# Performance work log

Measured on AMD Instinct MI355X. Metric: run time of the kernel, lower is better.

## Reference

```python
"""Hybrid decoder layer: parallel head groups of multi-head latent attention (MLA,
DeepSeek-V3 style, decoupled rotary key) and forgetting attention (FoX), both
widened Mamba-block style with a SiLU gate path, one combined input projection,
one output projection, sandwich RMSNorm around the single mixer sub-layer.

Inputs:
  x          (BATCH, SEQ, D_MODEL) float32   residual stream
  positions  (BATCH, SEQ) int32              token positions (rotary in MLA heads)
  per-layer parameters stacked on a leading DEPTH axis.
Output:
  (BATCH, SEQ, D_MODEL)
"""
import jax, jax.numpy as jnp
from jax import lax
import numpy as np

D_MODEL = 2048
BATCH = 4
SEQ = 4096
DEPTH = 1

Q_BLOCK = 128
HEAD_WIDTH = 128
MLA_HEADS = (D_MODEL // 2) // HEAD_WIDTH
MLA_NOPE_DIM = 128
MLA_ROPE_DIM = 64
MLA_V_DIM = 128
MLA_QK_DIM = MLA_NOPE_DIM + MLA_ROPE_DIM
MLA_Q_RANK = 768
MLA_KV_RANK = 512
MLA_WIDTH = MLA_HEADS * MLA_V_DIM
FOX_HEADS = (D_MODEL // 2) // HEAD_WIDTH
FOX_HEAD_DIM = HEAD_WIDTH
FOX_WIDTH = FOX_HEADS * FOX_HEAD_DIM
D_MIX = MLA_WIDTH + FOX_WIDTH
ROPE_THETA = 10000.0
NORM_EPS = 1e-6
IN_SPLITS = (MLA_Q_RANK, MLA_KV_RANK, MLA_ROPE_DIM, MLA_WIDTH,
             FOX_WIDTH, FOX_WIDTH, FOX_WIDTH, FOX_HEADS, FOX_WIDTH)
D_IN = (MLA_Q_RANK + MLA_KV_RANK + MLA_ROPE_DIM + MLA_WIDTH
        + 4 * FOX_WIDTH + FOX_HEADS)


def _rms_norm(x, g):
    xf = x.astype(jnp.float32)
    y = xf * lax.rsqrt(jnp.mean(xf * xf, axis=-1, keepdims=True) + NORM_EPS)
    return (y * g.astype(jnp.float32)).astype(x.dtype)


def _rope_angles(positions, dim):
    inv_freq = ROPE_THETA ** (-jnp.arange(0, dim, 2, dtype=jnp.float32) / dim)
    ang = positions.astype(jnp.float32)[..., None] * inv_freq
    return jnp.cos(ang), jnp.sin(ang)


def _apply_rope(x, cos, sin):
    xf = x.astype(jnp.float32)
    half = xf.shape[-1] // 2
    x1, x2 = xf[..., :half], xf[..., half:]
    out = jnp.concatenate([x1 * cos - x2 * sin, x2 * cos + x1 * sin], axis=-1)
    return out.astype(x.dtype)


def _causal_block_sweep(score_fn, v):
    """Causal softmax attention over 128-query blocks.
    score_fn(start) -> float32 logits (B, H, Q_BLOCK, S); v: (B, S, H, dv).
    Returns (B, S, H*dv)."""
    b, seq = v.shape[0], v.shape[1]
    n_blocks = seq // Q_BLOCK
    key_pos = jnp.arange(seq)

    def one_block(i):
        start = i * Q_BLOCK
        logits = score_fn(start)
        q_pos = start + jnp.arange(Q_BLOCK)
        logits = jnp.where(key_pos[None, :] <= q_pos[:, None], logits, -jnp.inf)
        p = jax.nn.softmax(logits, axis=-1).astype(v.dtype)
        return jnp.einsum('bhqs,bshd->bqhd', p, v)

    out = lax.map(one_block, jnp.arange(n_blocks))
    return out.transpose(1, 0, 2, 3, 4).reshape(b, seq, -1)


def _mla_branch(q_lat, kv_lat, k_rope_raw, g_q, w_uq, g_kv, w_ukv, cos, sin):
    b, s, _ = q_lat.shape
    q = (_rms_norm(q_lat, g_q) @ w_uq).reshape(b, s, MLA_HEADS, MLA_QK_DIM)
    q_nope = q[..., :MLA_NOPE_DIM]
    q_rope = _apply_rope(q[..., MLA_NOPE_DIM:], cos[:, :, None, :], sin[:, :, None, :])
    kv = (_rms_norm(kv_lat, g_kv) @ w_ukv).reshape(b, s, MLA_HEADS, MLA_NOPE_DIM + MLA_V_DIM)
    k_nope, v = kv[..., :MLA_NOPE_DIM], kv[..., MLA_NOPE_DIM:]
    k_rope = _apply_rope(k_rope_raw, cos, sin)
    scale = MLA_QK_DIM ** -0.5

    def score(start):
        qn = lax.dynamic_slice_in_dim(q_nope, start, Q_BLOCK, axis=1)
        qr = lax.dynamic_slice_in_dim(q_rope, start, Q_BLOCK, axis=1)
        s_nope = jnp.einsum('bqhd,bshd->bhqs', qn, k_nope, preferred_element_type=jnp.float32)
        s_rope = jnp.einsum('bqhr,bsr->bhqs', qr, k_rope, preferred_element_type=jnp.float32)
        return (s_nope + s_rope) * scale

    return _causal_block_sweep(score, v)


def _fox_branch(q, k, v, f_logit, b_forget):
    b, s, _ = q.shape
    q = q.reshape(b, s, FOX_HEADS, FOX_HEAD_DIM)
    k = k.reshape(b, s, FOX_HEADS, FOX_HEAD_DIM)
    v = v.reshape(b, s, FOX_HEADS, FOX_HEAD_DIM)
    log_f = jax.nn.log_sigmoid(f_logit.astype(jnp.float32) + b_forget.astype(jnp.float32))
    c = jnp.cumsum(log_f, axis=1).transpose(0, 2, 1)
    scale = FOX_HEAD_DIM ** -0.5

    def score(start):
        qb = lax.dynamic_slice_in_dim(q, start, Q_BLOCK, axis=1)
        cq = lax.dynamic_slice_in_dim(c, start, Q_BLOCK, axis=2)
        logits = jnp.einsum('bqhd,bshd->bhqs', qb, k, preferred_element_type=jnp.float32) * scale
        return logits + cq[:, :, :, None] - c[:, :, None, :]

    return _causal_block_sweep(score, v)


def _hybrid_layer(x, cos, sin, g_pre, w_in, g_q, w_uq, g_kv, w_ukv, b_forget, w_out, g_post):
    h = _rms_norm(x, g_pre)
    proj = h @ w_in
    split_points = np.cumsum(IN_SPLITS)[:-1].tolist()
    (q_lat, kv_lat, k_rope_raw, gate_mla,
     fq, fk, fv, f_logit, gate_fox) = jnp.split(proj, split_points, axis=-1)
    o_mla = _mla_branch(q_lat, kv_lat, k_rope_raw, g_q, w_uq, g_kv, w_ukv, cos, sin) * jax.nn.silu(gate_mla)
    o_fox = _fox_branch(fq, fk, fv, f_logit, b_forget) * jax.nn.silu(gate_fox)
    o = jnp.concatenate([o_mla, o_fox], axis=-1) @ w_out
    return x + _rms_norm(o, g_post)


def setup_inputs(seed: int = 0) -> dict:
    key = jax.random.key(seed)
    ks = jax.random.split(key, 12)
    f32 = jnp.float32
    x = jax.random.normal(ks[0], (BATCH, SEQ, D_MODEL), f32)
    offsets = jax.random.randint(ks[1], (BATCH, 1), 0, 1024, dtype=jnp.int32)
    positions = jnp.arange(SEQ, dtype=jnp.int32)[None, :] + offsets
    g_pre = 1.0 + 0.02 * jax.random.normal(ks[2], (DEPTH, D_MODEL), f32)
    w_in = jax.random.normal(ks[3], (DEPTH, D_MODEL, D_IN), f32) * D_MODEL ** -0.5
    g_q_latent = 1.0 + 0.02 * jax.random.normal(ks[4], (DEPTH, MLA_Q_RANK), f32)
    w_uq = jax.random.normal(ks[5], (DEPTH, MLA_Q_RANK, MLA_HEADS * MLA_QK_DIM), f32) * MLA_Q_RANK ** -0.5
    g_kv_latent = 1.0 + 0.02 * jax.random.normal(ks[6], (DEPTH, MLA_KV_RANK), f32)
    w_ukv = jax.random.normal(ks[7], (DEPTH, MLA_KV_RANK, MLA_HEADS * (MLA_NOPE_DIM + MLA_V_DIM)), f32) * MLA_KV_RANK ** -0.5
    b_forget = 3.0 + 0.1 * jax.random.normal(ks[8], (DEPTH, FOX_HEADS), f32)
    w_out = jax.random.normal(ks[9], (DEPTH, D_MIX, D_MODEL), f32) * D_MIX ** -0.5
    g_post = 1.0 + 0.02 * jax.random.normal(ks[10], (DEPTH, D_MODEL), f32)
    return {"x": x, "positions": positions, "g_pre": g_pre, "w_in": w_in,
            "g_q_latent": g_q_latent, "w_uq": w_uq, "g_kv_latent": g_kv_latent,
            "w_ukv": w_ukv, "b_forget": b_forget, "w_out": w_out, "g_post": g_post}


def reference(x, positions, g_pre, w_in, g_q_latent, w_uq, g_kv_latent, w_ukv, b_forget, w_out, g_post):
    cos, sin = _rope_angles(positions, MLA_ROPE_DIM)
    for l in range(DEPTH):
        x = _hybrid_layer(x, cos, sin, g_pre[l], w_in[l], g_q_latent[l], w_uq[l],
                          g_kv_latent[l], w_ukv[l], b_forget[l], w_out[l], g_post[l])
    return x
```

## Files before the change

kernel.hip:

```cpp
#include <hip/hip_runtime.h>
#include <hip/hip_cooperative_groups.h>
#include <cstdio>
#include <cstdint>
namespace cg = cooperative_groups;

#ifndef PROBE_REP0
#define PROBE_REP0 1
#endif
#ifndef PROBE_REP1
#define PROBE_REP1 1
#endif
#ifndef PROBE_REP2
#define PROBE_REP2 1
#endif
#ifndef PROBE_REP3
#define PROBE_REP3 1
#endif
#ifndef PROBE_REP4
#define PROBE_REP4 1
#endif
#ifndef PROBE_REP5
#define PROBE_REP5 1
#endif
#ifndef PROBE_DUP
// ... 158 lines not shown
typedef unsigned u32x2 __attribute__((ext_vector_type(2)));
typedef short bf16x8 __attribute__((ext_vector_type(8)));
typedef short s16x4 __attribute__((ext_vector_type(4)));
typedef float f32x16 __attribute__((ext_vector_type(16)));
#define LAS __attribute__((address_space(3)))

constexpr int BATCH = 4, SEQ = 4096, DM = 2048, M = BATCH * SEQ;
constexpr int NH = 8, QKD = 192, QRANK = 768, KVRANK = 512, DIN = 6472;
constexpr int NIN_PAD = 6656;
constexpr float EPS = 1e-6f;
constexpr float LOG2E = 1.4426950408889634f;
constexpr float C2M = 0.07216878364870322f * LOG2E;
constexpr float C2F = 0.08838834764831845f * LOG2E;

constexpr size_t MiB = 1u << 20;
constexpr size_t WS_RSTDX = 0, WS_PARTQ = 1 * MiB, WS_PARTKV = 2 * MiB, WS_PARTY = 3 * MiB, WS_FLOG = 5 * MiB, WS_CF = 6 * MiB, WS_COS = 7 * MiB, WS_SIN = 9 * MiB;
constexpr size_t WS_CTL = 11 * MiB, CTL_BYTES = 16384;
constexpr size_t WS_WIN = 16 * MiB, WS_WUQ = 42 * MiB, WS_WUKV = 45 * MiB, WS_WOUT = 47 * MiB;
constexpr size_t WS_XB = 56 * MiB, WS_O = 56 * MiB;
constexpr size_t WS_QLAT = 120 * MiB, WS_KVLAT = 144 * MiB, WS_G = 160 * MiB;
constexpr size_t WS_QF = 224 * MiB, WS_Y = 224 * MiB, WS_KF = 256 * MiB, WS_VF = 288 * MiB;
constexpr size_t WS_QM = 320 * MiB, WS_KM = 368 * MiB, WS_VM = 416 * MiB, WS_END = 448 * MiB;

constexpr int LDS_BYTES = 147456;

__device__ __forceinline__ unsigned f2bf(float f) { unsigned u = __builtin_bit_cast(unsigned, f); return (u + 0x7fffu + ((u >> 16) & 1u)) >> 16; }
__device__ __forceinline__ unsigned pk2(float lo, float hi) { return pg8::cvt_pk_bf16(lo, hi); }
__device__ __forceinline__ float bflo(unsigned w) { return __builtin_bit_cast(float, w << 16); }
__device__ __forceinline__ float bfhi(unsigned w) { return __builtin_bit_cast(float, w & 0xffff0000u); }
__device__ __forceinline__ float wave_sum(float v) {
#pragma unroll
    for (int o = 1; o < 64; o <<= 1) v += __shfl_xor(v, o);
    return v;
}
__device__ __forceinline__ float silu_f(float v) { return v * __builtin_amdgcn_rcpf(1.f + __builtin_amdgcn_exp2f(-v * LOG2E)); }
__device__ __forceinline__ u32x4 pack8f(f32x4 a, f32x4 b) { u32x4 w; w.x = pk2(a[0], a[1]); w.y = pk2(a[2], a[3]); w.z = pk2(b[0], b[1]); w.w = pk2(b[2], b[3]); return w; }

typedef pg8::f32x4 af4;
struct EpiIn {
    static constexpr bool PERM = true, AFTER_DRAIN = false;
    const float* rstd_x; bf16 *qlat, *kvlat, *G, *Qf, *Kf, *Vf, *Km; float *flog, *partq, *partkv; const float *cosT, *sinT;
    __device__ __forceinline__ void operator()(const af4 (&acc)[2][2][4][2], const pg8::Unit& u, int wr, int wc, int fr, int fq) const {
        const int pn = u.pn; const int row0 = u.pm * 256 + wr * 64 + fr;
        if (pn == 25) {
            if (wc == 0) {
#pragma unroll
                for (int ai = 0; ai < 2; ++ai)
#pragma unroll
                    for (int m = 0; m < 4; ++m) { const int row = row0 + ai * 128 + m * 16; const float rs = rstd_x[row];
                        f32x4 o1[2], o2[2];
#pragma unroll
                        for (int n = 0; n < 2; ++n) { const f32x4 c = *(const f32x4*)(cosT + (size_t)row * 32 + 8 * fq + 4 * n), s = *(const f32x4*)(sinT + (size_t)row * 32 + 8 * fq + 4 * n);
// ... 74 lines not shown
                *(u32x4*)(Vm + (size_t)row * 1024 + pn * 128 + wc * 32 + 8 * fq) = pack8f(acc[ai][1][m][0] * rs, acc[ai][1][m][1] * rs); }
    }
};
struct EpiOut {
    static constexpr bool PERM = true, AFTER_DRAIN = false;
    bf16* Y; float* party;
    __device__ __forceinline__ void operator()(const af4 (&acc)[2][2][4][2], const pg8::Unit& u, int wr, int wc, int fr, int fq) const {
        const int pn = u.pn; const int row0 = u.pm * 256 + wr * 64 + fr; const int col0 = pn * 256 + wc * 32 + 8 * fq;
#pragma unroll
        for (int ai = 0; ai < 2; ++ai)
#pragma unroll
            for (int m = 0; m < 4; ++m) { const int row = row0 + ai * 128 + m * 16; float ss = 0.f;
#pragma unroll
                for (int bj = 0; bj < 2; ++bj) { const f32x4 v0 = acc[ai][bj][m][0], v1 = acc[ai][bj][m][1];
                    ss += (v0[0] * v0[0] + v0[1] * v0[1]) + (v0[2] * v0[2] + v0[3] * v0[3]) + (v1[0] * v1[0] + v1[1] * v1[1]) + (v1[2] * v1[2] + v1[3] * v1[3]);
                    *(u32x4*)(Y + (size_t)row * 2048 + col0 + bj * 128) = pack8f(v0, v1); }
                ss += __shfl_xor(ss, 16); ss += __shfl_xor(ss, 32); if (fq == 0) party[(size_t)row * 32 + pn * 4 + wc] = ss; }
    }
};

namespace att {
constexpr int KVBLK = 64, QBLK = 32, QB = 256;
constexpr int SHM_K = 24576, SHM_V = 16384;
constexpr int OFF_K = 0, OFF_V = 2 * SHM_K, OFF_CK = OFF_V + 2 * SHM_V, OFF_WS = OFF_CK + 512, OFF_QP = OFF_WS + 2048;
constexpr float THR = 8.f;
#define KSWZ(row, colB) ((row) * 256 + ((colB) ^ (((row) & 7) << 4)))
#define SBAR() __builtin_amdgcn_sched_barrier(0)
__device__ __forceinline__ int v_st(int k, int c) { const int kk = (k & ~0xC) | ((k & 4) << 1) | ((k & 8) >> 1); return ((kk >> 3) * 4 + (c >> 5)) * 512 + ((kk & 7) * 32 + (c & 31)) * 2; }
__device__ __forceinline__ int v_rd_base(int lane) { return ((lane & 3) << 3) | (((lane >> 2) & 3) << 6) | (((lane >> 4) & 1) << 5) | (((lane >> 5) & 1) << 8); }
constexpr int v_rd_off(int d0, int ks, int half) { return d0 * 512 + ks * 4096 + half * 2048; }
__device__ __forceinline__ int crow(int r, int hi) { return (r & 3) + 8 * (r >> 2) + 4 * hi; }
__device__ __forceinline__ unsigned cvtpk(float lo, float hi) { unsigned r; asm volatile("v_cvt_pk_bf16_f32 %0, %1, %2" : "=v"(r) : "v"(lo), "v"(hi)); return r; }

__device__ __forceinline__ void mask_tile(f32x16& p0, f32x16& p1, int dq) {
    const float NEG = -__builtin_inff();
#pragma unroll
    for (int r = 0; r < 16; ++r) { const int c = (r & 3) + 8 * (r >> 2);
        if (dq - c < 0) p0[r] = NEG;
        if (dq - c - 32 < 0) p1[r] = NEG; }
}
__device__ __forceinline__ void softmax_tile(f32x16& p0, f32x16& p1, float& m_reg, float& l_reg, float& alpha, bf16x8& pa0, bf16x8& pa1, bf16x8& pa2, bf16x8& pa3) {
    float pmax = p0[0];
#pragma unroll
    for (int r = 1; r < 16; ++r) pmax = fmaxf(pmax, p0[r]);
#pragma unroll
    for (int r = 0; r < 16; ++r) pmax = fmaxf(pmax, p1[r]);
    { auto rr = __builtin_amdgcn_permlane32_swap(__float_as_uint(pmax), __float_as_uint(pmax), false, false);
      pmax = fmaxf(__uint_as_float(rr[0]), __uint_as_float(rr[1])); }
    float mn;
    if (__builtin_expect(__all(pmax - m_reg <= THR), 1)) { mn = m_reg; alpha = 1.f; }
    else { mn = fmaxf(m_reg, pmax); alpha = __builtin_amdgcn_exp2f(m_reg - mn); m_reg = mn; }
#pragma unroll
    for (int r = 0; r < 16; ++r) { p0[r] = __builtin_amdgcn_exp2f(p0[r] - mn); p1[r] = __builtin_amdgcn_exp2f(p1[r] - mn); }
    float ps = 0.f;
#pragma unroll
    for (int r = 0; r < 16; ++r) ps += p0[r];
#pragma unroll
    for (int r = 0; r < 16; ++r) ps += p1[r];
    { auto rr = __builtin_amdgcn_permlane32_swap(__float_as_uint(ps), __float_as_uint(ps), false, false);
      ps = __uint_as_float(rr[0]) + __uint_as_float(rr[1]); }
    l_reg = l_reg * alpha + ps;
#define PK4(P, B_, OUT) do { unsigned a0 = cvtpk(P[B_+0], P[B_+1]), a1 = cvtpk(P[B_+2], P[B_+3]);                          \
        unsigned b0 = cvtpk(P[B_+4], P[B_+5]), b1 = cvtpk(P[B_+6], P[B_+7]);                                             \
        auto r0 = __builtin_amdgcn_permlane32_swap(a0, b0, false, false); auto r1 = __builtin_amdgcn_permlane32_swap(a1, b1, false, false); \
        u32x4 w = {r0[0], r1[0], r0[1], r1[1]}; OUT = *reinterpret_cast<bf16x8*>(&w); } while (0)
    PK4(p0, 0, pa0); PK4(p0, 8, pa1); PK4(p1, 0, pa2); PK4(p1, 8, pa3);
#undef PK4
}
template <int DQK>
__device__ __forceinline__ void qkt(f32x16& p0, f32x16& p1, const char* Kb, int r32, int hi, const bf16x8* qr, const char* qpk) {
    p0 = f32x16{}; p1 = f32x16{};
    const char* kb[4];
#pragma unroll
    for (int dd = 0; dd < 4; ++dd) kb[dd] = Kb + KSWZ(r32, (dd * 16 + hi * 8) * 2);
#pragma unroll
    for (int d0 = 0; d0 < 8; ++d0) { const char* a = kb[d0 & 3] + (d0 >> 2) * 128;
        bf16x8 b0 = *reinterpret_cast<const bf16x8*>(a);
        bf16x8 b1 = *reinterpret_cast<const bf16x8*>(a + 32 * 256);
        bf16x8 qf; if (DQK == 128 && d0 >= 4) qf = *reinterpret_cast<const bf16x8*>(qpk + (d0 - 4) * 1024); else qf = qr[d0];
        p0 = __builtin_amdgcn_mfma_f32_32x32x16_bf16(b0, qf, p0, 0, 0, 0);
        p1 = __builtin_amdgcn_mfma_f32_32x32x16_bf16(b1, qf, p1, 0, 0, 0); }
    if constexpr (DQK == 192) {
#pragma unroll
        for (int d0 = 0; d0 < 4; ++d0) { const char* a = Kb + 16384 + r32 * 128 + (((d0 * 16 + hi * 8) * 2) ^ ((r32 & 7) << 4));
            bf16x8 b0 = *reinterpret_cast<const bf16x8*>(a);
            bf16x8 b1 = *reinterpret_cast<const bf16x8*>(a + 32 * 128);
            const bf16x8 qf = *reinterpret_cast<const bf16x8*>(qpk + d0 * 1024);
            p0 = __builtin_amdgcn_mfma_f32_32x32x16_bf16(b0, qf, p0, 0, 0, 0);
            p1 = __builtin_amdgcn_mfma_f32_32x32x16_bf16(b1, qf, p1, 0, 0, 0); }
    }
}
template <int VOFF>
__device__ __forceinline__ void pv_tile(f32x16* o, int vb0, bf16x8 pa0, bf16x8 pa1, bf16x8 pa2, bf16x8 pa3) {
#define TRRD(dst, off) asm volatile("ds_read_b64_tr_b16 %0, %1 offset:%2" : "=&v"(dst) : "v"(vb0), "i"(off) : "memory")
#define PV_D0(d0) do { s16x4 l0, l1, l2, l3, h0, h1, h2, h3; constexpr int b_ = VOFF + v_rd_off(d0, 0, 0); \
        TRRD(l0, b_); TRRD(h0, b_ + 2048); TRRD(l1, b_ + 4096); TRRD(h1, b_ + 6144); TRRD(l2, b_ + 8192); TRRD(h2, b_ + 10240); TRRD(l3, b_ + 12288); TRRD(h3, b_ + 14336); \
        asm volatile("s_waitcnt lgkmcnt(0)" ::: "memory"); SBAR(); \
        o[d0] = __builtin_amdgcn_mfma_f32_32x32x16_bf16(pa0, (bf16x8){l0[0], l0[1], l0[2], l0[3], h0[0], h0[1], h0[2], h0[3]}, o[d0], 0, 0, 0);   \
        o[d0] = __builtin_amdgcn_mfma_f32_32x32x16_bf16(pa1, (bf16x8){l1[0], l1[1], l1[2], l1[3], h1[0], h1[1], h1[2], h1[3]}, o[d0], 0, 0, 0);   \
        o[d0] = __builtin_amdgcn_mfma_f32_32x32x16_bf16(pa2, (bf16x8){l2[0], l2[1], l2[2], l2[3], h2[0], h2[1], h2[2], h2[3]}, o[d0], 0, 0, 0);   \
        o[d0] = __builtin_amdgcn_mfma_f32_32x32x16_bf16(pa3, (bf16x8){l3[0], l3[1], l3[2], l3[3], h3[0], h3[1], h3[2], h3[3]}, o[d0], 0, 0, 0); } while (0)
    PV_D0(0); PV_D0(1); PV_D0(2); PV_D0(3);
#undef PV_D0
#undef TRRD
}

template <int DQK, bool FOX>
__device__ __forceinline__ void attn_unit(char* lds, const bf16* Q, int ldq, const bf16* K, int ldk, const bf16* V, int ldv, const float* cfs, const bf16* Gp, bf16* Op, int qb) {
    const int tid = threadIdx.x, wid = __builtin_amdgcn_readfirstlane(tid >> 6), lane = tid & 63, r32 = lane & 31, hi = lane >> 5;
    const int q0 = qb * QB, NT = 4 * (qb + 1);
    char* K_lds = lds + OFF_K; char* V_lds = lds + OFF_V; float* ck_l = (float*)(lds + OFF_CK);
    float* wsf = (float*)(lds + OFF_WS) + wid * 64; float* li_l = wsf; float* al_l = wsf + 32;
    constexpr int NQR = DQK / 16 - 4;
    bf16x8 qr[NQR];
    char* qpk = lds + OFF_QP + wid * 4096 + (hi * 32 + r32) * 16;
    { const bf16* qp = Q + (size_t)(q0 + wid * QBLK + r32) * ldq + hi * 8;
#pragma unroll
      for (int d0 = 0; d0 < NQR; ++d0) qr[d0] = *(const bf16x8*)(qp + d0 * 16);
#pragma unroll
      for (int d0 = 0; d0 < 4; ++d0) *(bf16x8*)(qpk + d0 * 1024) = *(const bf16x8*)(qp + (NQR + d0) * 16); }
    float cq = 0.f; if constexpr (FOX) cq = cfs[q0 + wid * QBLK + r32];
    unsigned koff[2], voff[2], kroff = 0;
#pragma unroll
    for (int j = 0; j < 2; ++j) { const int p = wid + 8 * j;
        { const int row = 4 * p + (lane >> 4), c = (lane & 15) ^ (row & 7); koff[j] = (unsigned)(row * ldk + c * 8) * 2u; }
        { const int st = 2 * p + (lane >> 5), kk = 8 * (st >> 2) + ((lane & 31) >> 2), k = (kk & ~0xC) | ((kk & 4) << 1) | ((kk & 8) >> 1); voff[j] = (unsigned)(k * ldv + 32 * (st & 3) + 8 * (lane & 3)) * 2u; } }
    if constexpr (DQK == 192) { const int row = 8 * wid + (lane >> 3), c = (lane & 7) ^ (row & 7); kroff = (unsigned)(row * ldk + 128 + c * 8) * 2u; }
    const int vb0 = (int)(uintptr_t)V_lds + v_rd_base(lane);
    LAS unsigned char* ldsl = (LAS unsigned char*)(uintptr_t)(unsigned)(uintptr_t)lds;
#define A_DMA(t, bf) do { const char* kt_ = (const char*)K + (size_t)(t) * KVBLK * ldk * 2; const char* vt_ = (const char*)V + (size_t)(t) * KVBLK * ldv * 2; \
        _Pragma("unroll") for (int j_ = 0; j_ < 2; ++j_) { \
            __builtin_amdgcn_global_load_lds((const unsigned*)(kt_ + koff[j_]), (LAS unsigned*)(ldsl + OFF_K + (bf) * SHM_K + (wid + 8 * j_) * 1024), 16, 0, 0); \
            __builtin_amdgcn_global_load_lds((const unsigned*)(vt_ + voff[j_]), (LAS unsigned*)(ldsl + OFF_V + (bf) * SHM_V + (wid + 8 * j_) * 1024), 16, 0, 0); } \
        if constexpr (DQK == 192) __builtin_amdgcn_global_load_lds((const unsigned*)(kt_ + kroff), (LAS unsigned*)(ldsl + OFF_K + (bf) * SHM_K + 16384 + wid * 1024), 16, 0, 0); \
        if constexpr (FOX) { if (wid == 0) __builtin_amdgcn_global_load_lds((const unsigned*)(cfs + (t) * KVBLK + lane), (LAS unsigned*)(ldsl + OFF_CK + (bf) * 256), 4, 0, 0); } } while (0)
#define A_SYNC() do { asm volatile("s_waitcnt vmcnt(0)" ::: "memory"); __syncthreads(); } while (0)
    A_DMA(0, 0);
    A_SYNC();
    float m_reg = -1e30f, l_reg = 0.f; f32x16 o[4] = {};
#define A_STEP(KB, t) do { \
        if ((t) + 1 < NT) A_DMA((t) + 1, (KB) ^ 1); \
        const int jb_ = (t) - (NT - 4); \
        if (jb_ < 0 || 64 * jb_ <= 32 * wid + 31) { \
            f32x16 p0, p1; float alpha; bf16x8 pa0, pa1, pa2, pa3; \
            qkt<DQK>(p0, p1, K_lds + (KB) * SHM_K, r32, hi, qr, qpk); \
            if constexpr (FOX) { const float* ckp = ck_l + (KB) * 64 + 4 * hi; \
                _Pragma("unroll") for (int g_ = 0; g_ < 4; ++g_) { const f32x4 c0 = *(const f32x4*)(ckp + 8 * g_), c1 = *(const f32x4*)(ckp + 32 + 8 * g_); \
                    _Pragma("unroll") for (int e_ = 0; e_ < 4; ++e_) { p0[4 * g_ + e_] += cq - c0[e_]; p1[4 * g_ + e_] += cq - c1[e_]; } } } \
            if (jb_ >= 0 && 64 * jb_ + 63 > 32 * wid) mask_tile(p0, p1, 32 * wid + r32 - 64 * jb_ - 4 * hi); \
            softmax_tile(p0, p1, m_reg, l_reg, alpha, pa0, pa1, pa2, pa3); \
            if (__any(alpha < 1.f)) { if (hi == 0) al_l[r32] = alpha; asm volatile("s_waitcnt lgkmcnt(0)" ::: "memory"); \
                _Pragma("unroll") for (int d_ = 0; d_ < 4; ++d_) _Pragma("unroll") for (int r = 0; r < 16; ++r) o[d_][r] *= al_l[crow(r, hi)]; } \
            SBAR(); pv_tile<(KB) * SHM_V>(o, vb0, pa0, pa1, pa2, pa3); \
        } \
        A_SYNC(); } while (0)
    for (int t = 0; t < NT; t += 2) { A_STEP(0, t); A_STEP(1, t + 1); }
#undef A_STEP
#undef A_DMA
#undef A_SYNC
    if (hi == 0) li_l[r32] = l_reg; asm volatile("s_waitcnt lgkmcnt(0)" ::: "memory");
    bf16* stg = (bf16*)(lds + wid * 8192);
#pragma unroll
    for (int r = 0; r < 16; ++r) { const int orow = crow(r, hi); const float rl = __builtin_amdgcn_rcpf(li_l[orow]);
#pragma unroll
        for (int d0 = 0; d0 < 4; ++d0) stg[orow * 128 + d0 * 32 + r32] = (bf16)f2bf(o[d0][r] * rl); }
    asm volatile("s_waitcnt lgkmcnt(0)" ::: "memory");
#pragma unroll
    for (int i = 0; i < 8; ++i) { const int row = i * 4 + (lane >> 4), ch = lane & 15;
        const u32x4 v = *(const u32x4*)(stg + row * 128 + ch * 8);
        const size_t go = (size_t)(q0 + wid * QBLK + row) * 2048 + ch * 8;
        const u32x4 g = *(const u32x4*)(Gp + go); u32x4 w;
        w.x = cvtpk(bflo(v.x) * bflo(g.x), bfhi(v.x) * bfhi(g.x)); w.y = cvtpk(bflo(v.y) * bflo(g.y), bfhi(v.y) * bfhi(g.y));
        w.z = cvtpk(bflo(v.z) * bflo(g.z), bfhi(v.z) * bfhi(g.z)); w.w = cvtpk(bflo(v.w) * bflo(g.w), bfhi(v.w) * bfhi(g.w));
        *(u32x4*)(Op + go) = w; }
    __syncthreads();
}
#undef KSWZ
#undef SBAR
}

__device__ __forceinline__ void transpose_item(const float* W, int ldw, int K, const float* g, bf16* WT, int dst_row0, int src_col0, int nvalid, int k0, LAS float* scr, int lane) {
    const int n = lane & 31; const bool ok = (src_col0 >= 0) && (n < nvalid);
    float tv[32];
#pragma unroll
    for (int i = 0; i < 32; ++i) { const int kk = 2 * i + (lane >> 5); tv[i] = ok ? W[(size_t)(k0 + kk) * ldw + src_col0 + n] : 0.f; }
    if (g) {
#pragma unroll
        for (int i = 0; i < 32; ++i) tv[i] *= g[k0 + 2 * i + (lane >> 5)]; }
#pragma unroll
    for (int i = 0; i < 32; ++i) scr[(2 * i + (lane >> 5)) * 33 + n] = tv[i];
    asm volatile("s_waitcnt lgkmcnt(0)" ::: "memory");
    const int c = lane & 7;
#pragma unroll
    for (int j = 0; j < 4; ++j) { const int nn = (lane >> 3) + 8 * j; const LAS float* s = scr + (8 * c) * 33 + nn;
        u32x4 o; o.x = pk2(s[0 * 33], s[1 * 33]); o.y = pk2(s[2 * 33], s[3 * 33]); o.z = pk2(s[4 * 33], s[5 * 33]); o.w = pk2(s[6 * 33], s[7 * 33]);
        *(u32x4*)(WT + (size_t)(dst_row0 + nn) * K + k0 + 8 * c) = o; }
    asm volatile("s_waitcnt lgkmcnt(0)" ::: "memory");
}
// ... 64 lines not shown
            asm volatile("s_waitcnt vmcnt(0)" ::: "memory");
            const unsigned og = xb_add(&bar[XB_TOP], 1u);
            const unsigned tg = og / nx;
            if (og + 1u == (tg + 1u) * nx) xb_add(&bar[XB_TOPGEN], 1u);
            else XB_SPIN(xb_ld(&bar[XB_TOPGEN]) == tg, bar);
            __builtin_amdgcn_fence(__ATOMIC_ACQUIRE, "agent");
            xb_add(&bar[XB_XGEN(b.x)], 1u);
            asm volatile("s_waitcnt vmcnt(0)" ::: "memory");
        } else {
            XB_SPIN(xb_ld(&bar[XB_XGEN(b.x)]) == gen, bar);
            __builtin_amdgcn_fence(__ATOMIC_ACQUIRE, "agent");
            asm volatile("s_waitcnt vmcnt(0)" ::: "memory");
        }
    }
    __syncthreads();
}

struct Args { const float* x; const int* pos; const float* g_pre; const float* w_in; const float* g_q; const float* w_uq; const float* g_kv; const float* w_ukv;
              const float* b_forget; const float* w_out; const float* g_post; float* out; unsigned char* ws; int ph_lo, ph_hi; };

__global__ void __launch_bounds__(512, 2) hybrid_fwd(Args a) {
    extern __shared__ __attribute__((aligned(16))) unsigned char lds[];
    cg::grid_group grid = cg::this_grid();
    const int tid = threadIdx.x, lane = tid & 63, wave = __builtin_amdgcn_readfirstlane(tid >> 6);
    const int G = gridDim.x, bx = blockIdx.x; const int vcu = (G % 8 == 0) ? (bx % 8) * (G / 8) + bx / 8 : bx;
    unsigned char* ws = a.ws;
    float* rstd_x = (float*)(ws + WS_RSTDX); float* partq = (float*)(ws + WS_PARTQ); float* partkv = (float*)(ws + WS_PARTKV); float* party = (float*)(ws + WS_PARTY);
    float* flog = (float*)(ws + WS_FLOG); float* cf = (float*)(ws + WS_CF); float* cosT = (float*)(ws + WS_COS); float* sinT = (float*)(ws + WS_SIN);
    bf16* Win_t = (bf16*)(ws + WS_WIN); bf16* Wuq_t = (bf16*)(ws + WS_WUQ); bf16* Wukv_t = (bf16*)(ws + WS_WUKV); bf16* Wout_t = (bf16*)(ws + WS_WOUT);
    bf16* Xb = (bf16*)(ws + WS_XB); bf16* Ob = (bf16*)(ws + WS_O); bf16* qlat = (bf16*)(ws + WS_QLAT); bf16* kvlat = (bf16*)(ws + WS_KVLAT); bf16* Gb = (bf16*)(ws + WS_G);
    bf16* Qf = (bf16*)(ws + WS_QF); bf16* Kf = (bf16*)(ws + WS_KF); bf16* Vf = (bf16*)(ws + WS_VF); bf16* Yb = (bf16*)(ws + WS_Y);
    bf16* Qm = (bf16*)(ws + WS_QM); bf16* Km = (bf16*)(ws + WS_KM); bf16* Vm = (bf16*)(ws + WS_VM);
    const int lo = a.ph_lo, hi = a.ph_hi;
#ifndef PH_MASK
#define PH_MASK 63
#endif
#define IN(k) (((PH_MASK >> (k)) & 1) && lo <= (k) && (k) < hi)
#define BOTH(k) (IN(k) && IN((k) + 1))
    LAS unsigned char* ldsl = (LAS unsigned char*)lds;
    volatile LAS unsigned* bst = (volatile LAS unsigned*)(ldsl + LDS_BYTES - 64);
    if (tid < 2) bst[tid] = 0u;
    __syncthreads();
    XcdBarrier xbar = xcd_barrier_post((unsigned*)(ws + WS_CTL), bst);

    if (IN(0)) for (int rep_ = 0; rep_ < PROBE_REP0; ++rep_) {
        LAS float* scr = (LAS float*)(ldsl + wave * 16384);
        const int gw = vcu * 8 + wave, NGW = G * 8;
        constexpr int I_IN = 32 * 208, I_UQ = 12 * 48, I_UKV = 8 * 64, I_OUT = 32 * 64, NITEMS = I_IN + I_UQ + I_UKV + I_OUT;
        for (int it = gw; it < NITEMS; it += NGW) {
            int r = it;
            if (r < I_IN) { const int kb = r / 208, nb = r % 208; int src, nv; win_src(nb * 32, src, nv); transpose_item(a.w_in, DIN, 2048, a.g_pre, Win_t, nb * 32, src, nv, kb * 64, scr, lane); continue; } r -= I_IN;
            if (r < I_UQ) { const int kb = r / 48, nb = r % 48; transpose_item(a.w_uq, 1536, 768, a.g_q, Wuq_t, nb * 32, wuq_src(nb * 32), 32, kb * 64, scr, lane); continue; } r -= I_UQ;
            if (r < I_UKV) { const int kb = r / 64, nb = r % 64; transpose_item(a.w_ukv, 2048, 512, a.g_kv, Wukv_t, nb * 32, nb * 32, 32, kb * 64, scr, lane); continue; } r -= I_UKV;
            { const int kb = r / 64, nb = r % 64; transpose_item(a.w_out, 2048, 2048, nullptr, Wout_t, nb * 32, nb * 32, 32, kb * 64, scr, lane); }
        }
        for (int m = gw; m < M; m += 2 * NGW) {
            const int m2 = m + NGW;
            const f32x4* xr = (const f32x4*)(a.x + (size_t)m * DM) + lane; const f32x4* xr2 = (const f32x4*)(a.x + (size_t)m2 * DM) + lane; f32x4 v[8], v2[8]; float s = 0.f, s2 = 0.f;
#pragma unroll
            for (int j = 0; j < 8; ++j) { v[j] = __builtin_nontemporal_load(xr + 64 * j); v2[j] = __builtin_nontemporal_load(xr2 + 64 * j); }
#pragma unroll
            for (int j = 0; j < 8; ++j) { s += (v[j][0] * v[j][0] + v[j][1] * v[j][1]) + (v[j][2] * v[j][2] + v[j][3] * v[j][3]); s2 += (v2[j][0] * v2[j][0] + v2[j][1] * v2[j][1]) + (v2[j][2] * v2[j][2] + v2[j][3] * v2[j][3]); }
            s = wave_sum(s); s2 = wave_sum(s2);
            if (lane == 0) { rstd_x[m] = 1.f / sqrtf(s * (1.f / DM) + EPS); rstd_x[m2] = 1.f / sqrtf(s2 * (1.f / DM) + EPS); }
            u32x2* o8 = (u32x2*)(Xb + (size_t)m * DM) + lane; u32x2* o82 = (u32x2*)(Xb + (size_t)m2 * DM) + lane;
#pragma unroll
            for (int j = 0; j < 8; ++j) { u32x2 w; w.x = pk2(v[j][0], v[j][1]); w.y = pk2(v[j][2], v[j][3]); o8[64 * j] = w; u32x2 w2; w2.x = pk2(v2[j][0], v2[j][1]); w2.y = pk2(v2[j][2], v2[j][3]); o82[64 * j] = w2; }
        }
        for (int e = (vcu * 512 + tid); e < M * 32; e += G * 512) { const int row = e >> 5, i = e & 31;
            const float inv = exp2f(-(float)i * (13.287712379549449f / 32.f)); const float ang = (float)a.pos[row] * inv;
            const float n = rintf(ang * 0.15915494309189535f); float r = fmaf(-n, 6.28318548202514648f, ang); r = fmaf(-n, -1.7484555e-7f, r);
            cosT[e] = __cosf(r); sinT[e] = __sinf(r); }
    }
    if (BOTH(0)) grid.sync();

    if (IN(1)) for (int rep_ = 0; rep_ < PROBE_REP1; ++rep_) {
        pg8::Gemm g{Xb, Win_t, M, NIN_PAD, 2048}; pg8::StaticOrder S; S.init(M, NIN_PAD, G, bx);
        EpiIn E{rstd_x, qlat, kvlat, Gb, Qf, Kf, Vf, Km, flog, partq, partkv, cosT, sinT};
        pg8::gemm_phase<EpiIn, pg8::StaticOrder, true, true>(ldsl, g, S, E);
    }
    if (BOTH(1)) xcd_barrier(xbar);

    if (IN(2)) for (int rep_ = 0; rep_ < PROBE_REP2; ++rep_) {
        if (bx < BATCH * NH) {
            const int b = bx >> 3, h = bx & 7; const float bf = a.b_forget[h];
            const float* fl = flog + ((size_t)b * SEQ + 8 * tid) * 8 + h; float lf[8];
#pragma unroll
            for (int j = 0; j < 8; ++j) lf[j] = fl[j * 8] + bf;
#pragma unroll
            for (int j = 0; j < 8; ++j) { const float z = lf[j]; lf[j] = fminf(z, 0.f) - log1pf(expf(-fabsf(z))); }
#pragma unroll
            for (int j = 1; j < 8; ++j) lf[j] += lf[j - 1];
            float incl = lf[7];
#pragma unroll
            for (int o = 1; o < 64; o <<= 1) { const float t = __shfl_up(incl, o); if (lane >= o) incl += t; }
            volatile LAS float* wtot = (volatile LAS float*)(ldsl + LDS_BYTES - 128);
            if (lane == 63) wtot[wave] = incl;
            __syncthreads();
            float off = incl - lf[7];
            for (int w2 = 0; w2 < wave; ++w2) off += wtot[w2];
            float* cp = cf + (size_t)bx * SEQ + 8 * tid;
            f32x4 o0, o1;
#pragma unroll
            for (int j = 0; j < 4; ++j) { o0[j] = (off + lf[j]) * LOG2E; o1[j] = (off + lf[4 + j]) * LOG2E; }
            *(f32x4*)cp = o0; *(f32x4*)(cp + 4) = o1;
            __syncthreads();
// ... 15 lines not shown
            for (int i = 0; i < 2; ++i) {
                const int qb = __builtin_amdgcn_readfirstlane(swp ? (i == 0 ? 8 + s : 7 - s) : (i == 0 ? 15 - s : s));
                att::attn_unit<192, false>((char*)lds, Qm + rb * 1536 + hd * 192, 1536, Km + rb * 1536 + hd * 192, 1536, Vm + rb * 1024 + hd * 128, 1024, nullptr,
                                           Gb + rb * 2048 + hd * 128, Ob + rb * 2048 + hd * 128, qb);
            }
#pragma unroll 1
            for (int i = 0; i < 2; ++i) {
                const int qb = __builtin_amdgcn_readfirstlane(swp ? (i == 0 ? 15 - s : s) : (i == 0 ? 8 + s : 7 - s));
                att::attn_unit<128, true>((char*)lds, Qf + rb * 1024 + hd * 128, 1024, Kf + rb * 1024 + hd * 128, 1024, Vf + rb * 1024 + hd * 128, 1024, cf + (size_t)(b * 8 + hd) * SEQ,
                                          Gb + rb * 2048 + 1024 + hd * 128, Ob + rb * 2048 + 1024 + hd * 128, qb);
            }
        }
    }
    if (BOTH(3)) xcd_barrier(xbar);

    if (IN(4)) for (int rep_ = 0; rep_ < PROBE_REP4; ++rep_) {
        pg8::Gemm g{Ob, Wout_t, M, 2048, 2048}; pg8::StaticOrder S; S.init(M, 2048, G, bx);
        EpiOut E{Yb, party};
        pg8::gemm_phase<EpiOut, pg8::StaticOrder, true, true>(ldsl, g, S, E);
    }
    if (BOTH(4)) xcd_barrier(xbar);

    if (IN(5)) for (int rep_ = 0; rep_ < PROBE_REP5; ++rep_) {
        const int gw = vcu * 8 + wave, NGW = G * 8;
        const f32x4* gp = (const f32x4*)a.g_post + lane; f32x4 gv[8];
#pragma unroll
        for (int j = 0; j < 8; ++j) gv[j] = gp[64 * j];
        for (int m = gw; m < M; m += 2 * NGW) {
            const int m2 = m + NGW;
            float s = (lane < 32) ? party[(size_t)m * 32 + lane] : 0.f, s2 = (lane < 32) ? party[(size_t)m2 * 32 + lane] : 0.f;
            const f32x4* xr = (const f32x4*)(a.x + (size_t)m * DM) + lane; const f32x4* xr2 = (const f32x4*)(a.x + (size_t)m2 * DM) + lane;
            const u32x2* yr = (const u32x2*)(Yb + (size_t)m * DM) + lane; const u32x2* yr2 = (const u32x2*)(Yb + (size_t)m2 * DM) + lane;
            f32x4 xv[8], xv2[8]; u32x2 y[8], y2[8];
#pragma unroll
            for (int j = 0; j < 8; ++j) { xv[j] = __builtin_nontemporal_load(xr + 64 * j); xv2[j] = __builtin_nontemporal_load(xr2 + 64 * j); y[j] = __builtin_nontemporal_load(yr + 64 * j); y2[j] = __builtin_nontemporal_load(yr2 + 64 * j); }
            s = wave_sum(s); s2 = wave_sum(s2);
            const float rs = 1.f / sqrtf(s * (1.f / DM) + EPS), rs2 = 1.f / sqrtf(s2 * (1.f / DM) + EPS);
            f32x4* orow = (f32x4*)(a.out + (size_t)m * DM) + lane; f32x4* orow2 = (f32x4*)(a.out + (size_t)m2 * DM) + lane;
#pragma unroll
            for (int j = 0; j < 8; ++j) {
                f32x4 o; o[0] = xv[j][0] + bflo(y[j].x) * rs * gv[j][0]; o[1] = xv[j][1] + bfhi(y[j].x) * rs * gv[j][1]; o[2] = xv[j][2] + bflo(y[j].y) * rs * gv[j][2]; o[3] = xv[j][3] + bfhi(y[j].y) * rs * gv[j][3];
                __builtin_nontemporal_store(o, orow + 64 * j);
                f32x4 o2; o2[0] = xv2[j][0] + bflo(y2[j].x) * rs2 * gv[j][0]; o2[1] = xv2[j][1] + bfhi(y2[j].x) * rs2 * gv[j][1]; o2[2] = xv2[j][2] + bflo(y2[j].y) * rs2 * gv[j][2]; o2[3] = xv2[j][3] + bfhi(y2[j].y) * rs2 * gv[j][3];
                __builtin_nontemporal_store(o2, orow2 + 64 * j); }
        }
    }
// ... 31 lines not shown
```

Baseline: 1.147 ms.

## Triple-buffer attention K/V ring with producer waves and software-pipelined QK loads

Restructures the attention inner loop so that K tiles are prefetched two steps ahead and V one step ahead into a three-slot LDS ring. Only the first four waves issue the DMA, and the PV product of the previous tile is overlapped with the QK^T of the current one. Barriers now use partial vmcnt waits instead of a full drain each step, and QK^T loads are software-pipelined through a rotating register set. LDS use grows to 160 KiB, and laundered lane/tid values are added to limit register pressure. This raises LDS footprint and adds more complex barrier logic in exchange for better overlap of memory traffic and MFMA work.

Result: no change. 1.140 ms (-0.7%).

```diff
diff --git a/kernel.hip b/kernel.hip
--- a/kernel.hip
+++ b/kernel.hip
@@ -204,12 +204,13 @@
 constexpr size_t WS_QF = 224 * MiB, WS_Y = 224 * MiB, WS_KF = 256 * MiB, WS_VF = 288 * MiB;
 constexpr size_t WS_QM = 320 * MiB, WS_KM = 368 * MiB, WS_VM = 416 * MiB, WS_END = 448 * MiB;
 
-constexpr int LDS_BYTES = 147456;
+constexpr int LDS_BYTES = 163840;
 
 __device__ __forceinline__ unsigned f2bf(float f) { unsigned u = __builtin_bit_cast(unsigned, f); return (u + 0x7fffu + ((u >> 16) & 1u)) >> 16; }
 __device__ __forceinline__ unsigned pk2(float lo, float hi) { return pg8::cvt_pk_bf16(lo, hi); }
 __device__ __forceinline__ float bflo(unsigned w) { return __builtin_bit_cast(float, w << 16); }
 __device__ __forceinline__ float bfhi(unsigned w) { return __builtin_bit_cast(float, w & 0xffff0000u); }
+__device__ __forceinline__ int launder(int v) { asm volatile("" : "+v"(v)); return v; }
 __device__ __forceinline__ float wave_sum(float v) {
 #pragma unroll
     for (int o = 1; o < 64; o <<= 1) v += __shfl_xor(v, o);
@@ -330,7 +331,8 @@
 namespace att {
 constexpr int KVBLK = 64, QBLK = 32, QB = 256;
 constexpr int SHM_K = 24576, SHM_V = 16384;
-constexpr int OFF_K = 0, OFF_V = 2 * SHM_K, OFF_CK = OFF_V + 2 * SHM_V, OFF_WS = OFF_CK + 512, OFF_QP = OFF_WS + 2048;
+constexpr int NRING = 3;
+constexpr int OFF_K = 0, OFF_V = NRING * SHM_K, OFF_CK = OFF_V + NRING * SHM_V, OFF_WS = OFF_CK + 1024, OFF_QP = OFF_WS + 2048;
 constexpr float THR = 8.f;
 #define KSWZ(row, colB) ((row) * 256 + ((colB) ^ (((row) & 7) << 4)))
 #define SBAR() __builtin_amdgcn_sched_barrier(0)
@@ -375,28 +377,31 @@
     PK4(p0, 0, pa0); PK4(p0, 8, pa1); PK4(p1, 0, pa2); PK4(p1, 8, pa3);
 #undef PK4
 }
-template <int DQK>
+template <int DQK, int NPARK>
 __device__ __forceinline__ void qkt(f32x16& p0, f32x16& p1, const char* Kb, int r32, int hi, const bf16x8* qr, const char* qpk) {
+    constexpr int ND = DQK / 16, NQR = ND - NPARK;
     p0 = f32x16{}; p1 = f32x16{};
     const char* kb[4];
 #pragma unroll
     for (int dd = 0; dd < 4; ++dd) kb[dd] = Kb + KSWZ(r32, (dd * 16 + hi * 8) * 2);
-#pragma unroll
-    for (int d0 = 0; d0 < 8; ++d0) { const char* a = kb[d0 & 3] + (d0 >> 2) * 128;
-        bf16x8 b0 = *reinterpret_cast<const bf16x8*>(a);
-        bf16x8 b1 = *reinterpret_cast<const bf16x8*>(a + 32 * 256);
-        bf16x8 qf; if (DQK == 128 && d0 >= 4) qf = *reinterpret_cast<const bf16x8*>(qpk + (d0 - 4) * 1024); else qf = qr[d0];
-        p0 = __builtin_amdgcn_mfma_f32_32x32x16_bf16(b0, qf, p0, 0, 0, 0);
-        p1 = __builtin_amdgcn_mfma_f32_32x32x16_bf16(b1, qf, p1, 0, 0, 0); }
-    if constexpr (DQK == 192) {
-#pragma unroll
-        for (int d0 = 0; d0 < 4; ++d0) { const char* a = Kb + 16384 + r32 * 128 + (((d0 * 16 + hi * 8) * 2) ^ ((r32 & 7) << 4));
-            bf16x8 b0 = *reinterpret_cast<const bf16x8*>(a);
-            bf16x8 b1 = *reinterpret_cast<const bf16x8*>(a + 32 * 128);
-            const bf16x8 qf = *reinterpret_cast<const bf16x8*>(qpk + d0 * 1024);
-            p0 = __builtin_amdgcn_mfma_f32_32x32x16_bf16(b0, qf, p0, 0, 0, 0);
-            p1 = __builtin_amdgcn_mfma_f32_32x32x16_bf16(b1, qf, p1, 0, 0, 0); }
-    }
+    const char* kr = Kb + 16384 + r32 * 128;
+    const int rx = (r32 & 7) << 4;
+    bf16x8 kf[3][2], qf[3];
+#define QK_LD(set, d_) do { \
+            if ((d_) < 8) { const char* a_ = kb[(d_) & 3] + ((d_) >> 2) * 128; kf[set][0] = *reinterpret_cast<const bf16x8*>(a_); kf[set][1] = *reinterpret_cast<const bf16x8*>(a_ + 32 * 256); } \
+            else { const char* a_ = kr + (((((d_) - 8) * 16 + hi * 8) * 2) ^ rx); kf[set][0] = *reinterpret_cast<const bf16x8*>(a_); kf[set][1] = *reinterpret_cast<const bf16x8*>(a_ + 32 * 128); } \
+            if ((d_) >= NQR) qf[set] = *reinterpret_cast<const bf16x8*>(qpk + ((d_) - NQR) * 1024); } while (0)
+    QK_LD(0, 0); QK_LD(1, 1); SBAR();
+#pragma unroll
+    for (int d = 0; d < ND; ++d) {
+        const int cs = d % 3;
+        if (d + 2 < ND) { const int ns = (d + 2) % 3; if (ns == 0) QK_LD(0, d + 2); else if (ns == 1) QK_LD(1, d + 2); else QK_LD(2, d + 2); SBAR(); }
+        const bf16x8 q = (d < NQR) ? qr[d < NQR ? d : 0] : qf[cs];
+        p0 = __builtin_amdgcn_mfma_f32_32x32x16_bf16(kf[cs][0], q, p0, 0, 0, 0);
+        p1 = __builtin_amdgcn_mfma_f32_32x32x16_bf16(kf[cs][1], q, p1, 0, 0, 0);
+        SBAR();
+    }
+#undef QK_LD
 }
 template <int VOFF>
 __device__ __forceinline__ void pv_tile(f32x16* o, int vb0, bf16x8 pa0, bf16x8 pa1, bf16x8 pa2, bf16x8 pa3) {
@@ -416,72 +421,93 @@
 template <int DQK, bool FOX>
 __device__ __forceinline__ void attn_unit(char* lds, const bf16* Q, int ldq, const bf16* K, int ldk, const bf16* V, int ldv, const float* cfs, const bf16* Gp, bf16* Op, int qb) {
     const int tid = threadIdx.x, wid = __builtin_amdgcn_readfirstlane(tid >> 6), lane = tid & 63, r32 = lane & 31, hi = lane >> 5;
+    const bool grpA = wid < 4; const int w4 = wid & 3;
     const int q0 = qb * QB, NT = 4 * (qb + 1);
     char* K_lds = lds + OFF_K; char* V_lds = lds + OFF_V; float* ck_l = (float*)(lds + OFF_CK);
     float* wsf = (float*)(lds + OFF_WS) + wid * 64; float* li_l = wsf; float* al_l = wsf + 32;
-    constexpr int NQR = DQK / 16 - 4;
+    constexpr int NPARK = 4, NQR = DQK / 16 - NPARK;
     bf16x8 qr[NQR];
     char* qpk = lds + OFF_QP + wid * 4096 + (hi * 32 + r32) * 16;
-    { const bf16* qp = Q + (size_t)(q0 + wid * QBLK + r32) * ldq + hi * 8;
-#pragma unroll
-      for (int d0 = 0; d0 < NQR; ++d0) qr[d0] = *(const bf16x8*)(qp + d0 * 16);
-#pragma unroll
-      for (int d0 = 0; d0 < 4; ++d0) *(bf16x8*)(qpk + d0 * 1024) = *(const bf16x8*)(qp + (NQR + d0) * 16); }
-    float cq = 0.f; if constexpr (FOX) cq = cfs[q0 + wid * QBLK + r32];
-    unsigned koff[2], voff[2], kroff = 0;
-#pragma unroll
-    for (int j = 0; j < 2; ++j) { const int p = wid + 8 * j;
-        { const int row = 4 * p + (lane >> 4), c = (lane & 15) ^ (row & 7); koff[j] = (unsigned)(row * ldk + c * 8) * 2u; }
-        { const int st = 2 * p + (lane >> 5), kk = 8 * (st >> 2) + ((lane & 31) >> 2), k = (kk & ~0xC) | ((kk & 4) << 1) | ((kk & 8) >> 1); voff[j] = (unsigned)(k * ldv + 32 * (st & 3) + 8 * (lane & 3)) * 2u; } }
-    if constexpr (DQK == 192) { const int row = 8 * wid + (lane >> 3), c = (lane & 7) ^ (row & 7); kroff = (unsigned)(row * ldk + 128 + c * 8) * 2u; }
+    unsigned koff, kroff = 0, voff;
+    { const int row = 4 * w4 + (lane >> 4), c = (lane & 15) ^ (row & 7); koff = (unsigned)(row * ldk + c * 8) * 2u; }
+    { const int s0 = 2 * w4 + (lane >> 5), kk = 8 * (s0 >> 2) + ((lane & 31) >> 2), k = (kk & ~0xC) | ((kk & 4) << 1) | ((kk & 8) >> 1); voff = (unsigned)(k * ldv + 32 * (s0 & 3) + 8 * (lane & 3)) * 2u; }
+    if constexpr (DQK == 192) { const int row = 8 * w4 + (lane >> 3), c = (lane & 7) ^ (row & 7); kroff = (unsigned)(row * ldk + 128 + c * 8) * 2u; }
     const int vb0 = (int)(uintptr_t)V_lds + v_rd_base(lane);
     LAS unsigned char* ldsl = (LAS unsigned char*)(uintptr_t)(unsigned)(uintptr_t)lds;
-#define A_DMA(t, bf) do { const char* kt_ = (const char*)K + (size_t)(t) * KVBLK * ldk * 2; const char* vt_ = (const char*)V + (size_t)(t) * KVBLK * ldv * 2; \
-        _Pragma("unroll") for (int j_ = 0; j_ < 2; ++j_) { \
-            __builtin_amdgcn_global_load_lds((const unsigned*)(kt_ + koff[j_]), (LAS unsigned*)(ldsl + OFF_K + (bf) * SHM_K + (wid + 8 * j_) * 1024), 16, 0, 0); \
-            __builtin_amdgcn_global_load_lds((const unsigned*)(vt_ + voff[j_]), (LAS unsigned*)(ldsl + OFF_V + (bf) * SHM_V + (wid + 8 * j_) * 1024), 16, 0, 0); } \
-        if constexpr (DQK == 192) __builtin_amdgcn_global_load_lds((const unsigned*)(kt_ + kroff), (LAS unsigned*)(ldsl + OFF_K + (bf) * SHM_K + 16384 + wid * 1024), 16, 0, 0); \
-        if constexpr (FOX) { if (wid == 0) __builtin_amdgcn_global_load_lds((const unsigned*)(cfs + (t) * KVBLK + lane), (LAS unsigned*)(ldsl + OFF_CK + (bf) * 256), 4, 0, 0); } } while (0)
-#define A_SYNC() do { asm volatile("s_waitcnt vmcnt(0)" ::: "memory"); __syncthreads(); } while (0)
-    A_DMA(0, 0);
-    A_SYNC();
-    float m_reg = -1e30f, l_reg = 0.f; f32x16 o[4] = {};
-#define A_STEP(KB, t) do { \
-        if ((t) + 1 < NT) A_DMA((t) + 1, (KB) ^ 1); \
-        const int jb_ = (t) - (NT - 4); \
-        if (jb_ < 0 || 64 * jb_ <= 32 * wid + 31) { \
-            f32x16 p0, p1; float alpha; bf16x8 pa0, pa1, pa2, pa3; \
-            qkt<DQK>(p0, p1, K_lds + (KB) * SHM_K, r32, hi, qr, qpk); \
-            if constexpr (FOX) { const float* ckp = ck_l + (KB) * 64 + 4 * hi; \
-                _Pragma("unroll") for (int g_ = 0; g_ < 4; ++g_) { const f32x4 c0 = *(const f32x4*)(ckp + 8 * g_), c1 = *(const f32x4*)(ckp + 32 + 8 * g_); \
-                    _Pragma("unroll") for (int e_ = 0; e_ < 4; ++e_) { p0[4 * g_ + e_] += cq - c0[e_]; p1[4 * g_ + e_] += cq - c1[e_]; } } } \
-            if (jb_ >= 0 && 64 * jb_ + 63 > 32 * wid) mask_tile(p0, p1, 32 * wid + r32 - 64 * jb_ - 4 * hi); \
-            softmax_tile(p0, p1, m_reg, l_reg, alpha, pa0, pa1, pa2, pa3); \
-            if (__any(alpha < 1.f)) { if (hi == 0) al_l[r32] = alpha; asm volatile("s_waitcnt lgkmcnt(0)" ::: "memory"); \
-                _Pragma("unroll") for (int d_ = 0; d_ < 4; ++d_) _Pragma("unroll") for (int r = 0; r < 16; ++r) o[d_][r] *= al_l[crow(r, hi)]; } \
-            SBAR(); pv_tile<(KB) * SHM_V>(o, vb0, pa0, pa1, pa2, pa3); \
-        } \
-        A_SYNC(); } while (0)
-    for (int t = 0; t < NT; t += 2) { A_STEP(0, t); A_STEP(1, t + 1); }
-#undef A_STEP
-#undef A_DMA
-#undef A_SYNC
+#define DMA_K(t, bf) do { const char* kt_ = (const char*)K + (size_t)(t) * KVBLK * ldk * 2; \
+        _Pragma("unroll") for (int j_ = 0; j_ < 4; ++j_) \
+            __builtin_amdgcn_global_load_lds((const unsigned*)(kt_ + koff + (size_t)j_ * 16 * ldk * 2), (LAS unsigned*)(ldsl + OFF_K + (bf) * SHM_K + (w4 + 4 * j_) * 1024), 16, 0, 0); \
+        if constexpr (DQK == 192) { _Pragma("unroll") for (int j_ = 0; j_ < 2; ++j_) \
+            __builtin_amdgcn_global_load_lds((const unsigned*)(kt_ + kroff + (size_t)j_ * 32 * ldk * 2), (LAS unsigned*)(ldsl + OFF_K + (bf) * SHM_K + 16384 + (w4 + 4 * j_) * 1024), 16, 0, 0); } \
+        if constexpr (FOX) { __builtin_amdgcn_global_load_lds((const unsigned*)(cfs + (t) * KVBLK + lane), (LAS unsigned*)(ldsl + OFF_CK + ((t) & 3) * 256), 4, 0, 0); } } while (0)
+#define DMA_V(t, bf) do { const char* vt_ = (const char*)V + (size_t)(t) * KVBLK * ldv * 2; \
+        _Pragma("unroll") for (int j_ = 0; j_ < 4; ++j_) \
+            __builtin_amdgcn_global_load_lds((const unsigned*)(vt_ + voff + (size_t)j_ * 16 * ldv * 2), (LAS unsigned*)(ldsl + OFF_V + (bf) * SHM_V + (w4 + 4 * j_) * 1024), 16, 0, 0); } while (0)
+#define BAR_L() asm volatile("s_waitcnt lgkmcnt(0)\n\ts_barrier" ::: "memory")
+#define BAR_VL() asm volatile("s_waitcnt vmcnt(0) lgkmcnt(0)\n\ts_barrier" ::: "memory")
+    constexpr int NDK = 4 + (DQK == 192 ? 2 : 0) + (FOX ? 1 : 0), NDV = 4;
+#define BAR_VN(n) asm volatile("s_waitcnt vmcnt(%0) lgkmcnt(0)\n\ts_barrier" :: "n"(n) : "memory")
+    if (grpA) { DMA_K(0, 0); DMA_K(1, 1); DMA_V(0, 0); }
+    { const bf16* qp = Q + (size_t)(q0 + wid * QBLK + r32) * ldq + hi * 8;
+#pragma unroll
+      for (int d0 = 0; d0 < NQR; ++d0) qr[d0] = *(const bf16x8*)(qp + d0 * 16);
+#pragma unroll
+      for (int d0 = 0; d0 < NPARK; ++d0) *(bf16x8*)(qpk + d0 * 1024) = *(const bf16x8*)(qp + (NQR + d0) * 16); }
+    float cq = 0.f; if constexpr (FOX) cq = cfs[q0 + wid * QBLK + r32];
+    BAR_VL();
+    if (!grpA) BAR_L();
+    float m_reg = -1e30f, l_reg = 0.f; f32x16 o[4] = {}; f32x16 p0, p1; bf16x8 pa0 = {}, pa1 = {}, pa2 = {}, pa3 = {};
+#define ACTW(tt) ((tt) - (NT - 4) < 0 || 64 * ((tt) - (NT - 4)) <= 32 * wid + 31)
+    int rc = 0, rp = 2, rn = 1;
+#pragma unroll 1
+    for (int t = 0; t < NT; ++t) {
+        if (grpA) { if (t + 2 < NT) DMA_K(t + 2, rp); if (t + 1 < NT) DMA_V(t + 1, rn); }
+        const int jb_ = t - (NT - 4); const bool act_ = ACTW(t);
+        if (act_) qkt<DQK, NPARK>(p0, p1, K_lds + rc * SHM_K, r32, hi, qr, qpk);
+        if (t > 0 && ACTW(t - 1)) { SBAR(); pv_tile<0>(o, vb0 + rp * SHM_V, pa0, pa1, pa2, pa3); }
+        BAR_L();
+        if (act_) { float alpha;
+            if constexpr (FOX) { const float* ckp = ck_l + (t & 3) * 64 + 4 * hi;
+#pragma unroll
+                for (int g_ = 0; g_ < 4; ++g_) { const f32x4 c0 = *(const f32x4*)(ckp + 8 * g_), c1 = *(const f32x4*)(ckp + 32 + 8 * g_);
+#pragma unroll
+                    for (int e_ = 0; e_ < 4; ++e_) { p0[4 * g_ + e_] += cq - c0[e_]; p1[4 * g_ + e_] += cq - c1[e_]; } } }
+            if (jb_ >= 0 && 64 * jb_ + 63 > 32 * wid) mask_tile(p0, p1, 32 * wid + r32 - 64 * jb_ - 4 * hi);
+            softmax_tile(p0, p1, m_reg, l_reg, alpha, pa0, pa1, pa2, pa3);
+            if (__any(alpha < 1.f)) { if (hi == 0) al_l[r32] = alpha; asm volatile("s_waitcnt lgkmcnt(0)" ::: "memory");
+#pragma unroll
+                for (int d_ = 0; d_ < 4; ++d_)
+#pragma unroll
+                    for (int r = 0; r < 16; ++r) o[d_][r] *= al_l[crow(r, hi)]; }
+        }
+        if (t + 2 < NT) BAR_VN(NDK + NDV); else if (t + 1 < NT) BAR_VN(NDV); else BAR_VN(0);
+        rp = rc; rc = rn; rn = (rn == NRING - 1) ? 0 : rn + 1;
+    }
+    if (ACTW(NT - 1)) { SBAR(); pv_tile<0>(o, vb0 + rp * SHM_V, pa0, pa1, pa2, pa3); }
+    if (grpA) BAR_L();
+#undef BAR_VN
+#undef ACTW
+#undef DMA_K
+#undef DMA_V
     if (hi == 0) li_l[r32] = l_reg; asm volatile("s_waitcnt lgkmcnt(0)" ::: "memory");
     bf16* stg = (bf16*)(lds + wid * 8192);
+    const int lane_e = launder(lane);
 #pragma unroll
     for (int r = 0; r < 16; ++r) { const int orow = crow(r, hi); const float rl = __builtin_amdgcn_rcpf(li_l[orow]);
 #pragma unroll
         for (int d0 = 0; d0 < 4; ++d0) stg[orow * 128 + d0 * 32 + r32] = (bf16)f2bf(o[d0][r] * rl); }
     asm volatile("s_waitcnt lgkmcnt(0)" ::: "memory");
 #pragma unroll
-    for (int i = 0; i < 8; ++i) { const int row = i * 4 + (lane >> 4), ch = lane & 15;
+    for (int i = 0; i < 8; ++i) { const int row = i * 4 + (lane_e >> 4), ch = lane_e & 15;
         const u32x4 v = *(const u32x4*)(stg + row * 128 + ch * 8);
         const size_t go = (size_t)(q0 + wid * QBLK + row) * 2048 + ch * 8;
         const u32x4 g = *(const u32x4*)(Gp + go); u32x4 w;
         w.x = cvtpk(bflo(v.x) * bflo(g.x), bfhi(v.x) * bfhi(g.x)); w.y = cvtpk(bflo(v.y) * bflo(g.y), bfhi(v.y) * bfhi(g.y));
         w.z = cvtpk(bflo(v.z) * bflo(g.z), bfhi(v.z) * bfhi(g.z)); w.w = cvtpk(bflo(v.w) * bflo(g.w), bfhi(v.w) * bfhi(g.w));
         *(u32x4*)(Op + go) = w; }
-    __syncthreads();
+    BAR_VL();
+#undef BAR_L
+#undef BAR_VL
 }
 #undef KSWZ
 #undef SBAR
@@ -592,7 +618,7 @@
 __global__ void __launch_bounds__(512, 2) hybrid_fwd(Args a) {
     extern __shared__ __attribute__((aligned(16))) unsigned char lds[];
     cg::grid_group grid = cg::this_grid();
-    const int tid = threadIdx.x, lane = tid & 63, wave = __builtin_amdgcn_readfirstlane(tid >> 6);
+    const int tid_k = threadIdx.x, lane_k = tid_k & 63, wave = __builtin_amdgcn_readfirstlane(tid_k >> 6);
     const int G = gridDim.x, bx = blockIdx.x; const int vcu = (G % 8 == 0) ? (bx % 8) * (G / 8) + bx / 8 : bx;
     unsigned char* ws = a.ws;
     float* rstd_x = (float*)(ws + WS_RSTDX); float* partq = (float*)(ws + WS_PARTQ); float* partkv = (float*)(ws + WS_PARTKV); float* party = (float*)(ws + WS_PARTY);
@@ -609,11 +635,12 @@
 #define BOTH(k) (IN(k) && IN((k) + 1))
     LAS unsigned char* ldsl = (LAS unsigned char*)lds;
     volatile LAS unsigned* bst = (volatile LAS unsigned*)(ldsl + LDS_BYTES - 64);
-    if (tid < 2) bst[tid] = 0u;
+    if (tid_k < 2) bst[tid_k] = 0u;
     __syncthreads();
     XcdBarrier xbar = xcd_barrier_post((unsigned*)(ws + WS_CTL), bst);
 
     if (IN(0)) for (int rep_ = 0; rep_ < PROBE_REP0; ++rep_) {
+        const int lane = launder(lane_k), tid = launder(tid_k);
         LAS float* scr = (LAS float*)(ldsl + wave * 16384);
         const int gw = vcu * 8 + wave, NGW = G * 8;
         constexpr int I_IN = 32 * 208, I_UQ = 12 * 48, I_UKV = 8 * 64, I_OUT = 32 * 64, NITEMS = I_IN + I_UQ + I_UKV + I_OUT;
@@ -652,6 +679,7 @@
     if (BOTH(1)) xcd_barrier(xbar);
 
     if (IN(2)) for (int rep_ = 0; rep_ < PROBE_REP2; ++rep_) {
+        const int lane = launder(lane_k), tid = launder(tid_k);
         if (bx < BATCH * NH) {
             const int b = bx >> 3, h = bx & 7; const float bf = a.b_forget[h];
             const float* fl = flog + ((size_t)b * SEQ + 8 * tid) * 8 + h; float lf[8];
@@ -713,6 +741,7 @@
     if (BOTH(4)) xcd_barrier(xbar);
 
     if (IN(5)) for (int rep_ = 0; rep_ < PROBE_REP5; ++rep_) {
+        const int lane = launder(lane_k);
         const int gw = vcu * 8 + wave, NGW = G * 8;
         const f32x4* gp = (const f32x4*)a.g_post + lane; f32x4 gv[8];
 #pragma unroll
```
